# Kernel tuning notes

Hardware: AMD Instinct MI355X
Metric: run time of the kernel (lower is better)

Reference implementation:

```python
"""Hybrid parallel-branch decoder layer (Griffin-style gated merge of three mixers).

Inputs:
  x         (BATCH, SEQ, D_MODEL) float32 residual stream
  mem       (BATCH, MEM_LEN, D_MODEL) float32 fixed memory tokens
  positions (BATCH, SEQ) int32 absolute positions (rotary phase)
  per-layer parameters stacked along a leading DEPTH axis
Output:
  (BATCH, SEQ, D_MODEL) float32 residual stream after DEPTH layers.

Each layer: h = RMSNorm(x); one combined input projection of h feeds
  A) chunked causal gMLP spatial gating (chunks of 128, masked 128x128 per group)
  B) DeepSeek-style multi-head latent attention (low-rank q / kv, decoupled rotary key)
  C) 4-head cross-attention into the memory tokens
Each branch output is multiplied by a SiLU gate path of its own width, projected to
D_MODEL, merged with per-channel sigmoid gates computed from h, passed through one
output projection, RMSNorm-ed again (sandwich norm) and added to the residual.
"""
import jax, jax.numpy as jnp
from jax import lax
import numpy as np

D_MODEL = 2048
BATCH = 1
SEQ = 8192
DEPTH = 1

EPS = 1e-6
MEM_LEN = 256

CHUNK = 128
A_GROUP_DIM = 128
A_GROUPS = D_MODEL // A_GROUP_DIM
A_WIDTH = A_GROUPS * A_GROUP_DIM

QK_NOPE = 128
QK_ROPE = 64
V_DIM = 128
MLA_HEADS = D_MODEL // V_DIM
Q_LORA = 512
KV_LORA = 512
MLA_WIDTH = MLA_HEADS * V_DIM
QK_DIM = QK_NOPE + QK_ROPE
ROPE_THETA = 10000.0
Q_BLOCK = 128

MEM_HEADS = 4
MEM_HEAD_DIM = D_MODEL // MEM_HEADS
MEM_WIDTH = MEM_HEADS * MEM_HEAD_DIM

N_BRANCH = 3
BRANCH_WIDTH = D_MODEL

IN_SIZES = (A_WIDTH, A_WIDTH, A_WIDTH,
            Q_LORA, KV_LORA, QK_ROPE, MLA_WIDTH,
            MEM_WIDTH, MEM_WIDTH)
IN_TOTAL = int(sum(IN_SIZES))
IN_SPLITS = [int(o) for o in np.cumsum(IN_SIZES)[:-1]]


def rmsnorm(x, g):
    xf = x.astype(jnp.float32)
    xf = xf * lax.rsqrt(jnp.mean(xf * xf, axis=-1, keepdims=True) + EPS)
    return xf.astype(x.dtype) * g


def layernorm(x, g, b):
    xf = x.astype(jnp.float32)
    mu = jnp.mean(xf, axis=-1, keepdims=True)
    var = jnp.mean(jnp.square(xf - mu), axis=-1, keepdims=True)
    return ((xf - mu) * lax.rsqrt(var + EPS)).astype(x.dtype) * g + b


def rope_tables(positions):
    inv_freq = 1.0 / (ROPE_THETA ** (jnp.arange(0, QK_ROPE, 2, dtype=jnp.float32) / QK_ROPE))
    ang = positions.astype(jnp.float32)[..., None] * inv_freq
    return jnp.cos(ang), jnp.sin(ang)


def apply_rope(t, cos, sin):
    t1, t2 = jnp.split(t, 2, axis=-1)
    cos = cos.astype(t.dtype)
    sin = sin.astype(t.dtype)
    return jnp.concatenate([t1 * cos - t2 * sin, t2 * cos + t1 * sin], axis=-1)


def chunked_spatial_gating(u_raw, v_raw, ln_g, ln_b, w_s, b_s):
    B, S, _ = u_raw.shape
    u = jax.nn.gelu(u_raw)
    v = layernorm(jax.nn.gelu(v_raw), ln_g, ln_b)
    vc = v.reshape(B, S // CHUNK, CHUNK, A_GROUPS, A_GROUP_DIM)
    causal = jnp.tril(jnp.ones((CHUNK, CHUNK), dtype=w_s.dtype))
    ws = w_s * causal[None]
    sv = jnp.einsum('gts,bcsgd->bctgd', ws, vc) + b_s.T[None, None, :, :, None]
    return u * sv.reshape(B, S, A_WIDTH)


def latent_attention(c_q, c_kv, k_rope, cos, sin, q_norm_g, w_uq, kv_norm_g, w_ukv):
    B, S, _ = c_q.shape
    q = (rmsnorm(c_q, q_norm_g) @ w_uq).reshape(B, S, MLA_HEADS, QK_DIM)
    q_nope, q_pe = jnp.split(q, [QK_NOPE], axis=-1)
    q_pe = apply_rope(q_pe, cos[:, :, None, :], sin[:, :, None, :])
    q = jnp.concatenate([q_nope, q_pe], axis=-1)

    kv = (rmsnorm(c_kv, kv_norm_g) @ w_ukv).reshape(B, S, MLA_HEADS, QK_NOPE + V_DIM)
    k_nope, v = jnp.split(kv, [QK_NOPE], axis=-1)
    k_pe = apply_rope(k_rope, cos, sin)
    k_pe = jnp.broadcast_to(k_pe[:, :, None, :], (B, S, MLA_HEADS, QK_ROPE))
    k = jnp.concatenate([k_nope, k_pe], axis=-1)

    qh = q.transpose(0, 2, 1, 3)
    kh = k.transpose(0, 2, 1, 3)
    vh = v.transpose(0, 2, 1, 3)
    n_blk = S // Q_BLOCK
    q_blocks = qh.reshape(B, MLA_HEADS, n_blk, Q_BLOCK, QK_DIM).transpose(2, 0, 1, 3, 4)
    scale = QK_DIM ** -0.5
    key_pos = jnp.arange(S)

    def one_block(args):
        qi, bi = args
        s = jnp.einsum('bhqd,bhkd->bhqk', qi, kh).astype(jnp.float32) * scale
        q_pos = bi * Q_BLOCK + jnp.arange(Q_BLOCK)
        mask = key_pos[None, :] <= q_pos[:, None]
        s = jnp.where(mask[None, None], s, -1e30)
        p = jax.nn.softmax(s, axis=-1).astype(vh.dtype)
        return jnp.einsum('bhqk,bhkd->bhqd', p, vh)

    o = lax.map(one_block, (q_blocks, jnp.arange(n_blk)))
    return o.transpose(1, 0, 3, 2, 4).reshape(B, S, MLA_WIDTH)


def memory_attention(q_m, mem, mem_norm_g, w_mem_kv):
    B, S, _ = q_m.shape
    kv = rmsnorm(mem, mem_norm_g) @ w_mem_kv
    k_m, v_m = jnp.split(kv.reshape(B, MEM_LEN, 2, MEM_HEADS, MEM_HEAD_DIM), 2, axis=2)
    k_m, v_m = k_m[:, :, 0], v_m[:, :, 0]
    q = q_m.reshape(B, S, MEM_HEADS, MEM_HEAD_DIM)
    s = jnp.einsum('bshd,bmhd->bhsm', q, k_m).astype(jnp.float32) * (MEM_HEAD_DIM ** -0.5)
    p = jax.nn.softmax(s, axis=-1).astype(v_m.dtype)
    return jnp.einsum('bhsm,bmhd->bshd', p, v_m).reshape(B, S, MEM_WIDTH)


def hybrid_layer(x, mem, cos, sin, g_pre, w_in, a_ln_g, a_ln_b, a_w_s, a_b_s,
                 q_norm_g, w_uq, kv_norm_g, w_ukv, mem_norm_g, w_mem_kv,
                 w_gate, b_gate, w_branch, w_out, g_post):
    B, S, D = x.shape
    h = rmsnorm(x, g_pre)
    proj = h @ w_in
    u, v, z_a, c_q, c_kv, k_rope, z_b, q_m, z_m = jnp.split(proj, IN_SPLITS, axis=-1)

    y_a = chunked_spatial_gating(u, v, a_ln_g, a_ln_b, a_w_s, a_b_s) * jax.nn.silu(z_a)
    y_b = latent_attention(c_q, c_kv, k_rope, cos, sin, q_norm_g, w_uq, kv_norm_g, w_ukv) * jax.nn.silu(z_b)
    y_m = memory_attention(q_m, mem, mem_norm_g, w_mem_kv) * jax.nn.silu(z_m)

    y = jnp.stack([y_a, y_b, y_m], axis=2)
    p = jnp.einsum('bsnc,ncd->bsnd', y, w_branch)
    gates = jax.nn.sigmoid(h @ w_gate + b_gate).reshape(B, S, N_BRANCH, D)
    merged = jnp.sum(gates * p, axis=2)
    out = merged @ w_out
    return x + rmsnorm(out, g_post)


def setup_inputs(seed: int = 0) -> dict:
    key = jax.random.key(seed)
    ks = jax.random.split(key, 24)
    f32 = jnp.float32
    L, D = DEPTH, D_MODEL

    def w(k, shape, fan_in):
        return jax.random.normal(k, shape, f32) * (fan_in ** -0.5)

    def gain(k, shape):
        return 1.0 + 0.02 * jax.random.normal(k, shape, f32)

    def bias(k, shape):
        return 0.01 * jax.random.normal(k, shape, f32)

    return {
        "x": jax.random.normal(ks[0], (BATCH, SEQ, D), f32),
        "mem": jax.random.normal(ks[1], (BATCH, MEM_LEN, D), f32),
        "positions": jnp.broadcast_to(jnp.arange(SEQ, dtype=jnp.int32)[None], (BATCH, SEQ)),
        "g_pre": gain(ks[2], (L, D)),
        "w_in": w(ks[3], (L, D, IN_TOTAL), D),
        "a_ln_g": gain(ks[4], (L, A_WIDTH)),
        "a_ln_b": bias(ks[5], (L, A_WIDTH)),
        "a_w_s": w(ks[6], (L, A_GROUPS, CHUNK, CHUNK), CHUNK),
        "a_b_s": gain(ks[7], (L, A_GROUPS, CHUNK)),
        "q_norm_g": gain(ks[8], (L, Q_LORA)),
        "w_uq": w(ks[9], (L, Q_LORA, MLA_HEADS * QK_DIM), Q_LORA),
        "kv_norm_g": gain(ks[10], (L, KV_LORA)),
        "w_ukv": w(ks[11], (L, KV_LORA, MLA_HEADS * (QK_NOPE + V_DIM)), KV_LORA),
        "mem_norm_g": gain(ks[12], (L, D)),
        "w_mem_kv": w(ks[13], (L, D, 2 * MEM_WIDTH), D),
        "w_gate": w(ks[14], (L, D, N_BRANCH * D), D),
        "b_gate": bias(ks[15], (L, N_BRANCH * D)),
        "w_branch": w(ks[16], (L, N_BRANCH, BRANCH_WIDTH, D), BRANCH_WIDTH),
        "w_out": w(ks[17], (L, D, D), D),
        "g_post": gain(ks[18], (L, D)),
    }


def reference(x, mem, positions, g_pre, w_in, a_ln_g, a_ln_b, a_w_s, a_b_s,
              q_norm_g, w_uq, kv_norm_g, w_ukv, mem_norm_g, w_mem_kv,
              w_gate, b_gate, w_branch, w_out, g_post):
    cos, sin = rope_tables(positions)
    for l in range(DEPTH):
        x = hybrid_layer(x, mem, cos, sin, g_pre[l], w_in[l], a_ln_g[l], a_ln_b[l],
                         a_w_s[l], a_b_s[l], q_norm_g[l], w_uq[l], kv_norm_g[l], w_ukv[l],
                         mem_norm_g[l], w_mem_kv[l], w_gate[l], b_gate[l], w_branch[l],
                         w_out[l], g_post[l])
    return x
```

## Files before the change

### kernel.hip

```cpp
#include <hip/hip_runtime.h>
#include <hip/hip_cooperative_groups.h>
#include <cstdio>
#include <cstdint>
namespace cg = cooperative_groups;

#ifndef MK_SINGLE
#define MK_SINGLE 1
#endif

#define LAS __attribute__((address_space(3)))
typedef unsigned short bf16_t;
typedef short bf16x8 __attribute__((ext_vector_type(8)));
typedef short s16x4 __attribute__((ext_vector_type(4)));
typedef float f32x4 __attribute__((ext_vector_type(4)));
typedef float f32x2 __attribute__((ext_vector_type(2)));
typedef float f32x16 __attribute__((ext_vector_type(16)));
typedef unsigned u32x4 __attribute__((ext_vector_type(4)));
typedef unsigned u32x2 __attribute__((ext_vector_type(2)));

constexpr int S = 8192, D = 2048, ML = 256, NH = 16, DQK = 192, DV = 128;
constexpr int IN_TOTAL = 13376, NT_IN = 77;
constexpr float EPS = 1e-6f, LOG2E = 1.4426950408889634f;
constexpr float QSCALE = 0.07216878364870322f * 1.4426950408889634f;
constexpr float MSCALE = 0.04419417382415922f * 1.4426950408889634f;
// ... 86 lines not shown
#define PG8_SCHED __builtin_amdgcn_sched_barrier(0)
    Unit cur, nxt; int ui = 0;
    if (!S.next(0, cur)) return;
    f32x4 acc[2][2][4][2];
#pragma unroll
    for (int a = 0; a < 2; ++a)
#pragma unroll
        for (int b = 0; b < 2; ++b)
#pragma unroll
            for (int m = 0; m < 4; ++m)
#pragma unroll
                for (int n = 0; n < 2; ++n) acc[a][b][m][n] = (f32x4){0.f, 0.f, 0.f, 0.f};
    bf16x8 At[4][2], B0[2][2], B1[2][2];
    const char* cA = cur.A; const char* cB = cur.B;
#define PG8_KT(t) ((size_t)((t) & (nt - 1)) * kstep)
    PG8_STAGE(PG8_SB(0, 0), cB + PG8_KT(0), voffB); PG8_STAGE(PG8_SB(0, 1), cB + hstep + PG8_KT(0), voffB); PG8_STAGE(PG8_SA(0, 0), cA + PG8_KT(0), voffA); PG8_STAGE(PG8_SA(0, 1), cA + hstep + PG8_KT(0), voffA);
    if (wr == 1) PG8_BAR;
    PG8_WAIT_V(2); PG8_BAR;
    PG8_STAGE(PG8_SB(1, 0), cB + PG8_KT(1), voffB); PG8_STAGE(PG8_SA(1, 0), cA + PG8_KT(1), voffA); PG8_STAGE(PG8_SB(1, 1), cB + hstep + PG8_KT(1), voffB);
    PG8_WAIT_V(6); PG8_BAR;
    for (;;) {
        const bool has_next = S.next(ui + 1, nxt);
        const char* nA = has_next ? nxt.A : cA; const char* nB = has_next ? nxt.B : cB;
        for (int t = 0; t < nt; t += 2) {
            const bool last = (t == nt - 2);
            const char* a1 = cA + PG8_KT(t + 1);
            const char* a2 = (last ? nA : cA) + PG8_KT(t + 2); const char* b2 = (last ? nB : cB) + PG8_KT(t + 2);
            const char* a3 = (last ? nA : cA) + PG8_KT(t + 3); const char* b3 = (last ? nB : cB) + PG8_KT(t + 3);
            PG8_LDB(B0, 0, 0); PG8_LDB(B1, 0, 1); PG8_SCHED; PG8_LDA(At, 0, 0); PG8_STAGE(PG8_SA(1, 1), a1 + hstep, voffA);
            PG8_WAIT_V(8); PG8_WAIT_L(0); PG8_BAR; PG8_MMA(0, 0, At, B0); PG8_MMA(0, 1, At, B1); PG8_BAR; PG8_SCHED;
            PG8_LDA(At, 0, 1); PG8_STAGE(PG8_SB(0, 0), b2, voffB); PG8_STAGE(PG8_SB(0, 1), b2 + hstep, voffB); PG8_STAGE(PG8_SA(0, 0), a2, voffA);
            PG8_WAIT_V(8); PG8_WAIT_L(0); PG8_BAR; PG8_MMA(1, 0, At, B0); PG8_MMA(1, 1, At, B1); PG8_BAR; PG8_SCHED;
            PG8_LDB(B0, 1, 0); PG8_LDB(B1, 1, 1); PG8_SCHED; PG8_LDA(At, 1, 0); PG8_STAGE(PG8_SA(0, 1), a2 + hstep, voffA);
            PG8_WAIT_V(8); PG8_WAIT_L(0); PG8_BAR; PG8_MMA(0, 0, At, B0); PG8_MMA(0, 1, At, B1); PG8_BAR; PG8_SCHED;
            PG8_LDA(At, 1, 1); PG8_STAGE(PG8_SB(1, 0), b3, voffB); PG8_STAGE(PG8_SB(1, 1), b3 + hstep, voffB); PG8_STAGE(PG8_SA(1, 0), a3, voffA);
            PG8_WAIT_V(8); PG8_WAIT_L(0); PG8_BAR; PG8_MMA(1, 0, At, B0); PG8_MMA(1, 1, At, B1); PG8_BAR; PG8_SCHED;
        }
        if (wr == 0) PG8_BAR;
        E(acc, cur, wr, wc, fr, fq);
        if (!has_next) break;
        if (!E.keep_acc(cur)) {
#pragma unroll
        for (int a = 0; a < 2; ++a)
#pragma unroll
            for (int b = 0; b < 2; ++b)
#pragma unroll
// ... 203 lines not shown
        if (l < 48) { const int pm = 4 * x + (l & 3), pn = l >> 2; u.pm = pm; u.pn = pn; u.mode = M_QUP; u.A = (const char*)(ws + WS_CQ) + (size_t)pm * 256 * 512 * 2; u.B = (const char*)(ws + WS_WUQ) + (size_t)pn * 256 * 512 * 2; }
        else if (l < 112) { const int l2 = l - 48, pm = 4 * x + (l2 & 3), pn = l2 >> 2; u.pm = pm; u.pn = pn; u.mode = M_KVUP; u.A = (const char*)(ws + WS_CKV) + (size_t)pm * 256 * 512 * 2; u.B = (const char*)(ws + WS_WUKV) + (size_t)pn * 256 * 512 * 2; }
        else { const int l2 = l - 112, pm = 4 * x + (l2 & 3), h = l2 >> 2; u.pm = pm; u.pn = h; u.mode = M_MEMS; u.A = (const char*)(ws + WS_QMH) + ((size_t)h * S + pm * 256) * 512 * 2; u.B = (const char*)(ws + WS_KMH) + (size_t)h * ML * 512 * 2; }
        return true;
    }
};

struct EpiMulZ {
    __device__ __forceinline__ bool keep_acc(const Unit&) const { return false; }
    unsigned char* dout;
    __device__ __forceinline__ void operator()(f32x4 (&acc)[2][2][4][2], const Unit& u, int wr, int wc, int fr, int fq) const {
        bf16_t* Z = (bf16_t*)dout + (size_t)S * D; const int row0 = u.pm * 256, cb = u.pn * 256;
        EPI_LOOP_BEGIN
            bf16_t* p = Z + (size_t)(row0 + rt) * D + cb + ct; float z[8]; unpack8(*(const u32x4*)p, z);
#pragma unroll
            for (int j = 0; j < 8; ++j) v[j] *= z[j];
            *(u32x4*)p = pack8(v);
        EPI_LOOP_END
    }
};
struct SchedP3b {
    const unsigned char* ws; int G, c;
    __device__ __forceinline__ bool next(int i, Unit& u) const {
        if (i >= 1 || c >= 256) return false;
        const int l = c >> 3, pm = 4 * (c & 7) + (l & 3), hn = l >> 2, h = hn >> 1; u.pm = pm; u.pn = hn; u.mode = M_MULZ;
        u.A = (const char*)(ws + WS_P) + ((size_t)h * S + pm * 256) * 256 * 2; u.B = (const char*)(ws + WS_VMT) + (size_t)hn * 256 * 256 * 2; return true;
    }
};

struct EpiP4 {
    unsigned char* ws;
    __device__ __forceinline__ bool keep_acc(const Unit& u) const { return u.mode != M_BR2; }
    __device__ __forceinline__ void operator()(f32x4 (&acc)[2][2][4][2], const Unit& u, int wr, int wc, int fr, int fq) const {
        const int n = u.mode - M_BR0, row0 = u.pm * 256, cb = u.pn * 256;
        const bf16_t* G = (const bf16_t*)(ws + WS_G) + (size_t)n * D; bf16_t* MG = (bf16_t*)(ws + WS_MERGED); constexpr float GMIN = 9.094947e-13f;
#pragma unroll
        for (int ai = 0; ai < 2; ++ai) {
            u32x4 ga[4][2], gb[4][2];
#pragma unroll
            for (int m = 0; m < 4; ++m)
#pragma unroll
                for (int bj = 0; bj < 2; ++bj) { const size_t r = (size_t)(row0 + ai * 128 + wr * 64 + m * 16 + fr); const bf16_t* gp = G + r * 3 * D + cb + bj * 128 + wc * 32 + 8 * fq;
                    ga[m][bj] = *(const u32x4*)gp; if (n < 2) gb[m][bj] = *(const u32x4*)(gp + D); }
#pragma unroll
            for (int m = 0; m < 4; ++m)
#pragma unroll
                for (int bj = 0; bj < 2; ++bj) { float g[8]; unpack8(ga[m][bj], g);
                    if (n < 2) { float gn[8]; unpack8(gb[m][bj], gn);
// ... 106 lines not shown
          {P.in[15], (bf16_t*)(ws + WS_WIN), nullptr, D, 6144, 53 * 256, MAP_ID, 1.f},
          {P.in[10], (bf16_t*)(ws + WS_WUQ), P.in[9], 512, 3072, 0, MAP_UQ, QSCALE},
          {P.in[12], (bf16_t*)(ws + WS_WUKV), P.in[11], 512, 4096, 0, MAP_ID, 1.f},
          {P.in[14], (bf16_t*)(ws + WS_WMEM), nullptr, D, 4096, 0, MAP_ID, 1.f}};
      constexpr int NT0 = 32 * (IN_TOTAL / 64) + 32 * 96 + 8 * 48 + 8 * 64 + 32 * 64;
      wconv_run(seg, NT0, gw, NGW, scr, lane); }
    { u32x4* z = (u32x4*)((bf16_t*)(ws + WS_WIN) + (size_t)7232 * D); const int n16 = 192 * D * 2 / 16;
      for (int i = vcu * NTHREADS + tid; i < n16; i += G * NTHREADS) z[i] = (u32x4){0u, 0u, 0u, 0u}; }
    const int gwr = gw >= 416 ? gw - 416 : gw + NGW - 416;
    for (int m = gwr; m < S + ML; m += NGW) {
        if (m < S) rms_row_to_bf16(P.in[0] + (size_t)m * D, P.in[3], (bf16_t*)(ws + WS_H) + (size_t)m * D, lane);
        else rms_row_to_bf16(P.in[1] + (size_t)(m - S) * D, P.in[13], (bf16_t*)(ws + WS_MEMN) + (size_t)(m - S) * D, lane);
    }
    { const int* pos = (const int*)P.in[2]; f32x2* CS = (f32x2*)(ws + WS_CS);
      for (int e = vcu * NTHREADS + tid; e < S * 32; e += G * NTHREADS) { const int row = e >> 5, i = e & 31;
          const double inv = exp2(-(double)i * (13.287712379549449 / 32.0));
          const float invf = (float)inv; const float angf = (float)pos[row] * invf;
          const double a = (double)angf; const double k = rint(a * 0.15915494309189535); const float r = (float)(a - k * 6.283185307179586);
          CS[e] = (f32x2){__cosf(r), __sinf(r)}; } }
    { const float* w = P.in[7]; bf16_t* o = (bf16_t*)(ws + WS_WSM);
      for (int e = vcu * NTHREADS + tid; e < 16 * 128 * 128 / 2; e += G * NTHREADS) { const int idx = e * 2, t = (idx >> 7) & 127, s = idx & 127;
          const float a = s <= t ? w[idx] : 0.f, b = (s + 1) <= t ? w[idx + 1] : 0.f; ((unsigned*)o)[e] = cvt_pk_bf16(a, b); } }
}
__device__ __forceinline__ void phase_wconv2(const Ptrs& P, LAS unsigned char* lds, int vcu, int G, int lane, int wave) {
    unsigned char* ws = P.ws; LAS float* scr = (LAS float*)(lds + wave * 16384);
    const int gw = vcu * NWAVES + wave, NGW = G * NWAVES;
    const WSeg seg[4] = {
        {P.in[17], (bf16_t*)(ws + WS_WBR), nullptr, D, D, 0, MAP_ID, 1.f},
        {P.in[17] + (size_t)D * D, (bf16_t*)(ws + WS_WBR), nullptr, D, D, D, MAP_ID, 1.f},
        {P.in[17] + (size_t)2 * D * D, (bf16_t*)(ws + WS_WBR), nullptr, D, D, 2 * D, MAP_ID, 1.f},
        {P.in[18], (bf16_t*)(ws + WS_WOUT), nullptr, D, D, 0, MAP_ID, 1.f}};
    wconv_run(seg, 4 * 32 * 32, gw, NGW, scr, lane);
}

namespace att {
constexpr int NW = 8, QBLK = 32, KVBLK = 64, QB = 256;
constexpr int SHM_V = KVBLK * DV * 2, SHM_K = KVBLK * DQK * 2;
constexpr float THR = 6.f;
#define SBAR() __builtin_amdgcn_sched_barrier(0)
#define KSWZ(row, colB) ((row) * 384 + ((colB) ^ ((((row) >> 1) & 7) << 4)))
__device__ __forceinline__ int v_st(int k, int c) { const int kk = (k & ~0xC) | ((k & 4) << 1) | ((k & 8) >> 1); return ((kk >> 3) * 4 + (c >> 5)) * 512 + ((kk & 7) * 32 + (c & 31)) * 2; }
__device__ __forceinline__ int v_rd_base(int lane) { return ((lane & 3) << 3) | (((lane >> 2) & 3) << 6) | (((lane >> 4) & 1) << 5) | (((lane >> 5) & 1) << 8); }
constexpr int v_rd_off(int d0, int ks, int half) { return d0 * 512 + ks * 4096 + half * 2048; }
__device__ __forceinline__ int crow(int r, int hi) { return (r & 3) + 8 * (r >> 2) + 4 * hi; }
__device__ __forceinline__ void mask_tile(f32x16& p0, f32x16& p1, int dq) {
    const float NEG = -__builtin_inff();
#pragma unroll
    for (int r = 0; r < 16; ++r) { const int c = (r & 3) + 8 * (r >> 2); if (dq - c < 0) p0[r] = NEG; if (dq - c - 32 < 0) p1[r] = NEG; }
}
// ... 70 lines not shown
    int kis = 0, vis = 0, kq = 0, vp = 0;
#define ROTK(x) ((x) == 2 * SHM_K ? 0 : (x) + SHM_K)
#define ROTV(x) ((x) == 3 * SHM_V ? 0 : (x) + SHM_V)
#define DMA_TILE(t) do { const char* kt_ = (const char*)Kh + (size_t)(t) * SHM_K; const char* vt_ = (const char*)Vh + (size_t)(t) * SHM_V; \
        _Pragma("unroll") for (int j_ = 0; j_ < 3; ++j_) glds16(kt_ + kso[j_], (unsigned)__builtin_amdgcn_readfirstlane(lds0 + OFF3_K + kis + (wid * 3 + j_) * 1024)); \
        _Pragma("unroll") for (int j_ = 0; j_ < 2; ++j_) glds16(vt_ + vso[j_], (unsigned)__builtin_amdgcn_readfirstlane(lds0 + OFF3_V + vis + (wid * 2 + j_) * 1024)); \
        kis = ROTK(kis); vis = ROTV(vis); } while (0)
#define END_M() asm volatile("s_waitcnt vmcnt(0) lgkmcnt(0)\n\ts_barrier" ::: "memory")
#define END_V() asm volatile("s_waitcnt lgkmcnt(0)\n\ts_barrier" ::: "memory")
    int ko[4];
#pragma unroll
    for (int dd = 0; dd < 4; ++dd) ko[dd] = KSWZ(r32, (dd * 16 + hi * 8) * 2);
    const LAS char* vbb = (const LAS char*)lds + OFF3_V + v_rd_base(lane);
    DMA_TILE(0); DMA_TILE(1);
    bf16x8 qr[12];
#pragma unroll
    for (int d0 = 0; d0 < 12; ++d0) qr[d0] = *reinterpret_cast<const bf16x8*>(Qh + (size_t)(P0 + wid * QBLK + r32) * DQK + d0 * 16 + hi * 8);
#define RESC(a) do { if (__any((a) < 1.f)) { if (hi == 0) al_l[r32] = (a); asm volatile("s_waitcnt lgkmcnt(0)" ::: "memory"); \
        _Pragma("unroll") for (int d_ = 0; d_ < 4; ++d_) _Pragma("unroll") for (int r = 0; r < 16; ++r) o[d_][r] *= al_l[crow(r, hi)]; } } while (0)
    f32x16 p0, p1; float mn, al; bf16x8 pa0, pa1, pa2, pa3;
    END_M();
    if (lag) END_V();
    for (int i = 0; i < NT; ++i) {
        const char* kb_ = K_lds + kq; bf16x8 ka[8], kb2[8];
#define KLOAD(dst, blk) do { _Pragma("unroll") for (int dd = 0; dd < 4; ++dd) { const char* a = kb_ + ko[dd] + (blk) * 128; dst[2 * dd] = *reinterpret_cast<const bf16x8*>(a); dst[2 * dd + 1] = *reinterpret_cast<const bf16x8*>(a + 32 * 384); } } while (0)
#define KMMA(srcf, blk) do { _Pragma("unroll") for (int dd = 0; dd < 4; ++dd) { p0 = __builtin_amdgcn_mfma_f32_32x32x16_bf16(srcf[2 * dd], qr[(blk) * 4 + dd], p0, 0, 0, 0); p1 = __builtin_amdgcn_mfma_f32_32x32x16_bf16(srcf[2 * dd + 1], qr[(blk) * 4 + dd], p1, 0, 0, 0); } } while (0)
        SBAR();
        { _Pragma("unroll") for (int dd = 0; dd < 2; ++dd) { const char* a = kb_ + ko[dd]; ka[2 * dd] = *reinterpret_cast<const bf16x8*>(a); ka[2 * dd + 1] = *reinterpret_cast<const bf16x8*>(a + 32 * 384); } }
        SBAR();
        if (i >= 1) { pv_tile2(o, vbb + vp, pa0, pa1, pa2, pa3); vp = ROTV(vp); }
        SBAR();
        { p0 = f32x16{}; p1 = f32x16{};
          { _Pragma("unroll") for (int dd = 2; dd < 4; ++dd) { const char* a = kb_ + ko[dd]; ka[2 * dd] = *reinterpret_cast<const bf16x8*>(a); ka[2 * dd + 1] = *reinterpret_cast<const bf16x8*>(a + 32 * 384); } }
          KLOAD(kb2, 1); SBAR(); KMMA(ka, 0); SBAR(); KLOAD(ka, 2); SBAR(); KMMA(kb2, 1); SBAR(); KMMA(ka, 2);
#undef KLOAD
#undef KMMA
          kq = ROTK(kq); }
        END_M();
        if (i + 2 < NT) DMA_TILE(i + 2);
        SBAR();
        { const int kb_ = i * KVBLK; if (kb_ + KVBLK - 1 > qlo) mask_tile(p0, p1, qm - kb_); }
        partialSM(p0, p1, m_reg, mn, al); RESC(al);
        finishSM(p0, p1, al, l_reg, pa0, pa1, pa2, pa3);
        END_V();
    }
    SBAR(); pv_tile2(o, vbb + vp, pa0, pa1, pa2, pa3);
    if (!lag) END_V();
    if (hi == 0) li_l[r32] = l_reg; asm volatile("s_waitcnt lgkmcnt(0)" ::: "memory");
    float rli[16];
#pragma unroll
    for (int r = 0; r < 16; ++r) rli[r] = fast_rcp(li_l[crow(r, hi)]);
    __syncthreads();
    bf16_t* stg = (bf16_t*)lds + wid * 4096;
#pragma unroll
    for (int r = 0; r < 16; ++r) { const int orow = crow(r, hi);
#pragma unroll
        for (int d0 = 0; d0 < 4; ++d0) { const float v = o[d0][r] * rli[r]; const float vn = __shfl_xor(v, 1);
// ... 6 lines not shown
#pragma unroll
        for (int j = 0; j < 8; ++j) a[j] *= z[j];
        *(u32x4*)p = pack8(a); }
    __syncthreads();
#undef ROTK
#undef ROTV
#undef DMA_TILE
#undef END_M
#undef END_V
#undef RESC
}

struct MixRegs { u32x4 vq[4]; f32x2 mrq[4]; u32x4 uq[4], zq[4]; };
__device__ __forceinline__ void mixer_issue(unsigned char* ws, int chunk, int g, const int tid, MixRegs& R) {
    const int wid = __builtin_amdgcn_readfirstlane(tid >> 6), lane = tid & 63; const int rb = wid & 3, dh = wid >> 2;
    const bf16_t* Vg = (const bf16_t*)(ws + WS_VG); const f32x2* VMR = (const f32x2*)(ws + WS_VMR); const bf16_t* Ug = (const bf16_t*)(ws + WS_UG); const bf16_t* Za = (const bf16_t*)(ws + WS_ZA);
    const int sr = tid >> 4, sc = (tid & 15) * 8; const int row0 = chunk * 128, col0 = g * 128;
#pragma unroll
    for (int q = 0; q < 4; ++q) { const int s = q * 32 + sr; R.vq[q] = *(const u32x4*)(Vg + (size_t)(row0 + s) * D + col0 + sc); R.mrq[q] = VMR[row0 + s]; }
#pragma unroll
    for (int i = 0; i < 4; ++i) { const int id = lane + 64 * i, tr = id >> 3, ch = id & 7, t = rb * 32 + tr; const size_t off = (size_t)(row0 + t) * D + col0 + dh * 64 + ch * 8;
        R.uq[i] = *(const u32x4*)(Ug + off); R.zq[i] = *(const u32x4*)(Za + off); }
}
__device__ __forceinline__ void mixer_block(unsigned char* ws, const float* ln_g, const float* ln_b, const float* b_s, int chunk, int g, char* lds, const int tid, const MixRegs& R) {
    const int wid = __builtin_amdgcn_readfirstlane(tid >> 6), lane = tid & 63, r32 = lane & 31, hi = lane >> 5;
    const int rb = wid & 3, dh = wid >> 2;
    const int sr = tid >> 4, sc = (tid & 15) * 8; const int row0 = chunk * 128, col0 = g * 128;
    bf16_t* Ug = (bf16_t*)(ws + WS_UG); float bsq[4];
#pragma unroll
    for (int i = 0; i < 4; ++i) { const int id = lane + 64 * i, tr = id >> 3; bsq[i] = b_s[g * 128 + rb * 32 + tr]; }
    float lg[8], lb[8];
#pragma unroll
    for (int j = 0; j < 8; ++j) { lg[j] = ln_g[col0 + sc + j]; lb[j] = ln_b[col0 + sc + j]; }
#pragma unroll
    for (int q = 0; q < 4; ++q) { const f32x2 mr = R.mrq[q]; float v[8];
        unpack8(R.vq[q], v);
#pragma unroll
        for (int j = 0; j < 8; ++j) v[j] = (v[j] - mr.x) * mr.y * lg[j] + lb[j];
        *(u32x4*)(lds + (q >> 1) * SHM_V + v_st((q & 1) * 32 + sr, sc)) = pack8(v); }
    const bf16_t* Wm = (const bf16_t*)(ws + WS_WSM) + ((size_t)g * 128 + rb * 32 + r32) * 128;
    bf16x8 wa[2][4];
#pragma unroll
    for (int kt = 0; kt < 2; ++kt)
#pragma unroll
        for (int ks = 0; ks < 4; ++ks) wa[kt][ks] = *(const bf16x8*)(Wm + kt * 64 + ks * 16 + hi * 8);
    __syncthreads();
    const int vb0 = (int)(uintptr_t)lds + v_rd_base(lane);
    f32x16 o0 = {}, o1 = {};
    if (dh == 0) {
        { bf16x8 pa0 = wa[0][0], pa1 = wa[0][1], pa2 = wa[0][2], pa3 = wa[0][3]; PV_D0(o0, 0, 0); PV_D0(o1, 0, 1); }
        if (rb >= 2) { bf16x8 pa0 = wa[1][0], pa1 = wa[1][1], pa2 = wa[1][2], pa3 = wa[1][3]; PV_D0(o0, SHM_V, 0); PV_D0(o1, SHM_V, 1); }
    } else {
        { bf16x8 pa0 = wa[0][0], pa1 = wa[0][1], pa2 = wa[0][2], pa3 = wa[0][3]; PV_D0(o0, 0, 2); PV_D0(o1, 0, 3); }
        if (rb >= 2) { bf16x8 pa0 = wa[1][0], pa1 = wa[1][1], pa2 = wa[1][2], pa3 = wa[1][3]; PV_D0(o0, SHM_V, 2); PV_D0(o1, SHM_V, 3); }
    }
    float* stg = (float*)(lds + 2 * SHM_V) + wid * 2048;
#pragma unroll
    for (int r = 0; r < 16; ++r) { const int tr = crow(r, hi); stg[tr * 64 + r32] = o0[r]; stg[tr * 64 + 32 + r32] = o1[r]; }
    asm volatile("s_waitcnt lgkmcnt(0)" ::: "memory");
#pragma unroll
    for (int i = 0; i < 4; ++i) { const int id = lane + 64 * i, tr = id >> 3, ch = id & 7, t = rb * 32 + tr; const float bs = bsq[i];
        const size_t off = (size_t)(row0 + t) * D + col0 + dh * 64 + ch * 8;
        const f32x4 s0 = *(const f32x4*)(stg + tr * 64 + ch * 8), s1 = *(const f32x4*)(stg + tr * 64 + ch * 8 + 4);
        float u[8], z[8], y[8]; unpack8(R.uq[i], u); unpack8(R.zq[i], z);
#pragma unroll
        for (int j = 0; j < 4; ++j) { y[j] = u[j] * (s0[j] + bs) * z[j]; y[4 + j] = u[4 + j] * (s1[j] + bs) * z[4 + j]; }
        *(u32x4*)(Ug + off) = pack8(y); }
    __syncthreads();
}
#undef SBAR
}


#define XB_TMO      128
#define XB_XCNT(j)  (256  + 64 * (j))
#define XB_XSUB(j)  (1280 + 64 * (j))
#define XB_XGEN(j)  (2304 + 64 * (j))
#define XB_TOP      3328
#define XB_TOPGEN   3392
#define XCD_BAR_WORDS 3456
#define XB_SPIN_CAP (1u << 22)
__device__ __forceinline__ unsigned xb_ld(unsigned* p)              { return __hip_atomic_load(p, __ATOMIC_RELAXED, __HIP_MEMORY_SCOPE_AGENT); }
__device__ __forceinline__ unsigned xb_add(unsigned* p, unsigned v) { return __hip_atomic_fetch_add(p, v, __ATOMIC_RELAXED, __HIP_MEMORY_SCOPE_AGENT); }
__device__ __forceinline__ unsigned xb_xcc_id() { return (unsigned)__builtin_amdgcn_s_getreg((3 << 11) | 20) & 0xFu; }
// ... 35 lines not shown
        } else {
            XB_SPIN(xb_ld(&bar[XB_XGEN(x)]) == gen, bar);
            __builtin_amdgcn_fence(__ATOMIC_ACQUIRE, "agent");
            asm volatile("s_waitcnt vmcnt(0)" ::: "memory");
        }
    }
    __syncthreads();
}

typedef const __attribute__((address_space(4))) Ptrs* KargPtr;
#define PHASE_ENV() KargPtr kp_ = (KargPtr)__builtin_amdgcn_kernarg_segment_ptr(); asm volatile("" : "+s"(kp_)); \
    const int wave = wave0_; int lane = (int)__builtin_amdgcn_mbcnt_hi(~0u, __builtin_amdgcn_mbcnt_lo(~0u, 0u)); asm volatile("" : "+v"(lane)); const int tid = wave * 64 + lane; \
    int G = gridDim.x, c = blockIdx.x; asm volatile("" : "+s"(G), "+s"(c)); const int vcu = (G % 8 == 0) ? (c % 8) * (G / 8) + c / 8 : c; \
    unsigned char* ws = kp_->ws; unsigned char* dout = (unsigned char*)kp_->out; (void)lane; (void)wave; (void)vcu; (void)ws; (void)dout
__global__ void __launch_bounds__(NTHREADS, 2) hybrid_fwd(Ptrs Punused) {
    extern __shared__ __attribute__((aligned(16))) unsigned char lds_raw[];
    LAS unsigned char* lds = (LAS unsigned char*)lds_raw;
    const int wave0_ = __builtin_amdgcn_readfirstlane((int)threadIdx.x >> 6);
    int lo, hi; { KargPtr k0 = (KargPtr)__builtin_amdgcn_kernarg_segment_ptr(); lo = k0->ph_lo; hi = k0->ph_hi; }
#define IN(k) (lo <= (k) && (k) < hi)
#if MK_SINGLE
    volatile LAS unsigned* bst_ = (volatile LAS unsigned*)(lds + BARST_OFF);
    { if ((int)threadIdx.x == 0) { bst_[0] = 0u; bst_[1] = 0u; KargPtr k0 = (KargPtr)__builtin_amdgcn_kernarg_segment_ptr(); (void)xb_add(&((unsigned*)k0->ws)[XB_XCNT(xb_xcc_id())], 1u); } __syncthreads(); }
#define SEAM(k) do { if (IN(k) && IN((k) + 1)) { PHASE_ENV(); if (kp_->use_cg) cg::this_grid().sync(); else xcd_barrier((unsigned*)ws, bst_, tid); } } while (0)
#else
#define SEAM(k) do { } while (0)
#endif
    if (IN(0)) { PHASE_ENV(); Ptrs P; { const __attribute__((address_space(4))) unsigned long long* s_ = (const __attribute__((address_space(4))) unsigned long long*)kp_; unsigned long long* d_ = (unsigned long long*)&P; _Pragma("unroll") for (int i_ = 0; i_ < (int)(sizeof(Ptrs) / 8); ++i_) d_[i_] = s_[i_]; } phase0(P, lds, vcu, G, tid, lane, wave); }
    SEAM(0);
    if (IN(1)) { PHASE_ENV(); SchedP1 Sc{ws, G, c}; EpiP1 E{ws, dout, kp_->in[16]}; pg8::gemm_phase<2048>(lds, Sc, E, tid); }
    SEAM(1);
    if (IN(2)) { PHASE_ENV();
        { const f32x2* st = (const f32x2*)(ws + WS_VST); f32x2* mr = (f32x2*)(ws + WS_VMR);
          for (int row = c * 32 + (tid >> 4); row < S; row += G * 32) { const int sub = tid & 15;
              const f32x2 p0 = st[(size_t)sub * S + row], p1 = st[(size_t)(sub + 16) * S + row]; float s1 = p0.x + p1.x, s2 = p0.y + p1.y;
#pragma unroll
              for (int o = 1; o < 16; o <<= 1) { s1 += __shfl_xor(s1, o); s2 += __shfl_xor(s2, o); }
              const float mean = s1 * (1.f / D); const float var = fmaxf(s2 * (1.f / D) - mean * mean, 0.f); if (sub == 0) mr[row] = (f32x2){mean, 1.0f / sqrtf(var + EPS)}; } }
        SchedP2 Sc{ws, G, c}; EpiP2 E{ws, (LAS float*)(lds + XCH_OFF)}; pg8::gemm_phase<512>(lds, Sc, E, tid);
    }
    SEAM(2);
    if (IN(3)) {
        { PHASE_ENV(); if (vcu < 256) { const int h = vcu >> 4, x = vcu & 15;
            const bf16_t* Qh = (const bf16_t*)(ws + WS_QB) + (size_t)h * S * DQK; const bf16_t* Kh = (const bf16_t*)(ws + WS_KB) + (size_t)h * S * DQK; const bf16_t* Vh = (const bf16_t*)(ws + WS_VB) + (size_t)h * S * DV;
            bf16_t* ZY = (bf16_t*)dout + h * DV;
            att::attn_block3(Qh, Kh, Vh, ZY, (31 - x) * 256, (char*)lds_raw, tid); att::attn_block3(Qh, Kh, Vh, ZY, x * 256, (char*)lds_raw, tid); } }
        { PHASE_ENV(); SchedP3b Sc{ws, G, c}; EpiMulZ E{dout}; pg8::gemm_phase<256>(lds, Sc, E, tid); }
        { PHASE_ENV(); const float* lng = kp_->in[5]; const float* lnb = kp_->in[6]; const float* bs = kp_->in[8];
            att::MixRegs ra, rb;
            if (vcu < 1024) att::mixer_issue(ws, vcu >> 4, vcu & 15, tid, ra);
            for (int it = vcu; it < 1024; it += 2 * G) {
                const int it1 = it + G, it2 = it + 2 * G;
                if (it1 < 1024) att::mixer_issue(ws, it1 >> 4, it1 & 15, tid, rb);
                att::mixer_block(ws, lng, lnb, bs, it >> 4, it & 15, (char*)lds_raw, tid, ra);
                if (it1 >= 1024) break;
                if (it2 < 1024) att::mixer_issue(ws, it2 >> 4, it2 & 15, tid, ra);
                att::mixer_block(ws, lng, lnb, bs, it1 >> 4, it1 & 15, (char*)lds_raw, tid, rb);
            } }
        { PHASE_ENV(); Ptrs P; { const __attribute__((address_space(4))) unsigned long long* s_ = (const __attribute__((address_space(4))) unsigned long long*)kp_; unsigned long long* d_ = (unsigned long long*)&P; _Pragma("unroll") for (int i_ = 0; i_ < (int)(sizeof(Ptrs) / 8); ++i_) d_[i_] = s_[i_]; } phase_wconv2(P, lds, vcu, G, lane, wave); }
    }
    SEAM(3);
    if (IN(4)) { PHASE_ENV(); SchedP4 Sc{ws, dout, G, c}; EpiP4 E{ws}; pg8::gemm_phase<2048>(lds, Sc, E, tid); }
    SEAM(4);
    if (IN(5)) { PHASE_ENV(); SchedP5 Sc{ws, G, c}; EpiP5 E{ws, (float*)dout}; pg8::gemm_phase<2048>(lds, Sc, E, tid); }
    SEAM(5);
    if (IN(6)) { PHASE_ENV();
        const float* st = (const float*)(ws + WS_OST); const float* x = kp_->in[0]; const float* gp = kp_->in[19]; float* outp = (float*)dout;
        for (int row = vcu * NWAVES + wave; row < S; row += G * NWAVES) {
            float s = lane < 32 ? st[(size_t)lane * S + row] : 0.f; s = wave_sum(s);
            const float rs = 1.0f / sqrtf(s * (1.f / D) + EPS);
            const f32x4* xr = (const f32x4*)(x + (size_t)row * D); f32x4* orow = (f32x4*)(outp + (size_t)row * D); const f32x4* gr = (const f32x4*)gp; const u32x4* ob = (const u32x4*)((const bf16_t*)(ws + WS_MP) + (size_t)row * D);
#pragma unroll
            for (int j = 0; j < 4; ++j) { const int q = 64 * j + lane; float a[8]; unpack8(ob[q], a); const f32x4 x0 = xr[2 * q], x1 = xr[2 * q + 1], g0 = gr[2 * q], g1 = gr[2 * q + 1];
                orow[2 * q] = x0 + (f32x4){a[0], a[1], a[2], a[3]} * rs * g0; orow[2 * q + 1] = x1 + (f32x4){a[4], a[5], a[6], a[7]} * rs * g1; }
        }
    }
#undef IN
#undef SEAM
}

extern "C" void kernel_launch(void* const* d_in, const int* in_sizes, int n_in, void* d_out, int out_size, void* d_ws, size_t ws_size, hipStream_t stream) {
    static int grid = 0;
// ... 25 lines not shown
```

Baseline: 1.358 ms.

## Split phase 3 across workgroups: attention on 224, gMLP mixer and MulZ on 32

New measurement: 1.358 ms, median of 2. Within noise of the previous version (-0.0%).

```diff
diff --git a/kernel.hip b/kernel.hip
--- a/kernel.hip
+++ b/kernel.hip
@@ -132,6 +132,7 @@
     for (;;) {
         const bool has_next = S.next(ui + 1, nxt);
         const char* nA = has_next ? nxt.A : cA; const char* nB = has_next ? nxt.B : cB;
+#pragma unroll 1
         for (int t = 0; t < nt; t += 2) {
             const bool last = (t == nt - 2);
             const char* a1 = cA + PG8_KT(t + 1);
@@ -381,8 +382,8 @@
 struct SchedP3b {
     const unsigned char* ws; int G, c;
     __device__ __forceinline__ bool next(int i, Unit& u) const {
-        if (i >= 1 || c >= 256) return false;
-        const int l = c >> 3, pm = 4 * (c & 7) + (l & 3), hn = l >> 2, h = hn >> 1; u.pm = pm; u.pn = hn; u.mode = M_MULZ;
+        const int L = i * G + c; if (L >= 256) return false;
+        const int pm = L >> 3, hn = L & 7, h = hn >> 1; u.pm = pm; u.pn = hn; u.mode = M_MULZ;
         u.A = (const char*)(ws + WS_P) + ((size_t)h * S + pm * 256) * 256 * 2; u.B = (const char*)(ws + WS_VMT) + (size_t)hn * 256 * 256 * 2; return true;
     }
 };
@@ -535,9 +536,9 @@
       for (int e = vcu * NTHREADS + tid; e < 16 * 128 * 128 / 2; e += G * NTHREADS) { const int idx = e * 2, t = (idx >> 7) & 127, s = idx & 127;
           const float a = s <= t ? w[idx] : 0.f, b = (s + 1) <= t ? w[idx + 1] : 0.f; ((unsigned*)o)[e] = cvt_pk_bf16(a, b); } }
 }
-__device__ __forceinline__ void phase_wconv2(const Ptrs& P, LAS unsigned char* lds, int vcu, int G, int lane, int wave) {
+__device__ __forceinline__ void phase_wconv2(const Ptrs& P, LAS unsigned char* lds, int wg0, int nwg, int lane, int wave) {
     unsigned char* ws = P.ws; LAS float* scr = (LAS float*)(lds + wave * 16384);
-    const int gw = vcu * NWAVES + wave, NGW = G * NWAVES;
+    const int gw = wg0 * NWAVES + wave, NGW = nwg * NWAVES;
     const WSeg seg[4] = {
         {P.in[17], (bf16_t*)(ws + WS_WBR), nullptr, D, D, 0, MAP_ID, 1.f},
         {P.in[17] + (size_t)D * D, (bf16_t*)(ws + WS_WBR), nullptr, D, D, D, MAP_ID, 1.f},
@@ -654,17 +655,14 @@
     END_M();
     if (lag) END_V();
     for (int i = 0; i < NT; ++i) {
-        const char* kb_ = K_lds + kq; bf16x8 ka[8], kb2[8];
-#define KLOAD(dst, blk) do { _Pragma("unroll") for (int dd = 0; dd < 4; ++dd) { const char* a = kb_ + ko[dd] + (blk) * 128; dst[2 * dd] = *reinterpret_cast<const bf16x8*>(a); dst[2 * dd + 1] = *reinterpret_cast<const bf16x8*>(a + 32 * 384); } } while (0)
-#define KMMA(srcf, blk) do { _Pragma("unroll") for (int dd = 0; dd < 4; ++dd) { p0 = __builtin_amdgcn_mfma_f32_32x32x16_bf16(srcf[2 * dd], qr[(blk) * 4 + dd], p0, 0, 0, 0); p1 = __builtin_amdgcn_mfma_f32_32x32x16_bf16(srcf[2 * dd + 1], qr[(blk) * 4 + dd], p1, 0, 0, 0); } } while (0)
-        SBAR();
-        { _Pragma("unroll") for (int dd = 0; dd < 2; ++dd) { const char* a = kb_ + ko[dd]; ka[2 * dd] = *reinterpret_cast<const bf16x8*>(a); ka[2 * dd + 1] = *reinterpret_cast<const bf16x8*>(a + 32 * 384); } }
+        const char* kb_ = K_lds + kq; bf16x8 ka[6], kb2[6];
+#define KLOAD(dst, bt) do { _Pragma("unroll") for (int e = 0; e < 3; ++e) { const int d0 = 3 * (bt) + e; const char* a = kb_ + ko[d0 & 3] + (d0 >> 2) * 128; dst[2 * e] = *reinterpret_cast<const bf16x8*>(a); dst[2 * e + 1] = *reinterpret_cast<const bf16x8*>(a + 32 * 384); } } while (0)
+#define KMMA(srcf, bt) do { _Pragma("unroll") for (int e = 0; e < 3; ++e) { p0 = __builtin_amdgcn_mfma_f32_32x32x16_bf16(srcf[2 * e], qr[3 * (bt) + e], p0, 0, 0, 0); p1 = __builtin_amdgcn_mfma_f32_32x32x16_bf16(srcf[2 * e + 1], qr[3 * (bt) + e], p1, 0, 0, 0); } } while (0)
         SBAR();
         if (i >= 1) { pv_tile2(o, vbb + vp, pa0, pa1, pa2, pa3); vp = ROTV(vp); }
         SBAR();
         { p0 = f32x16{}; p1 = f32x16{};
-          { _Pragma("unroll") for (int dd = 2; dd < 4; ++dd) { const char* a = kb_ + ko[dd]; ka[2 * dd] = *reinterpret_cast<const bf16x8*>(a); ka[2 * dd + 1] = *reinterpret_cast<const bf16x8*>(a + 32 * 384); } }
-          KLOAD(kb2, 1); SBAR(); KMMA(ka, 0); SBAR(); KLOAD(ka, 2); SBAR(); KMMA(kb2, 1); SBAR(); KMMA(ka, 2);
+          KLOAD(ka, 0); SBAR(); KLOAD(kb2, 1); SBAR(); KMMA(ka, 0); SBAR(); KLOAD(ka, 2); SBAR(); KMMA(kb2, 1); SBAR(); KLOAD(kb2, 3); SBAR(); KMMA(ka, 2); SBAR(); KMMA(kb2, 3);
 #undef KLOAD
 #undef KMMA
           kq = ROTK(kq); }
@@ -717,44 +715,47 @@
     for (int i = 0; i < 4; ++i) { const int id = lane + 64 * i, tr = id >> 3, ch = id & 7, t = rb * 32 + tr; const size_t off = (size_t)(row0 + t) * D + col0 + dh * 64 + ch * 8;
         R.uq[i] = *(const u32x4*)(Ug + off); R.zq[i] = *(const u32x4*)(Za + off); }
 }
-__device__ __forceinline__ void mixer_block(unsigned char* ws, const float* ln_g, const float* ln_b, const float* b_s, int chunk, int g, char* lds, const int tid, const MixRegs& R) {
+struct MixInv { float bsq[4], lg[8], lb[8]; bf16x8 wa[2][4]; };
+__device__ __forceinline__ void mixer_inv(unsigned char* ws, const float* ln_g, const float* ln_b, const float* b_s, int g, const int tid, MixInv& I) {
+    const int wid = __builtin_amdgcn_readfirstlane(tid >> 6), lane = tid & 63, r32 = lane & 31, hi = lane >> 5; const int rb = wid & 3;
+    const int sc = (tid & 15) * 8, col0 = g * 128;
+#pragma unroll
+    for (int i = 0; i < 4; ++i) { const int id = lane + 64 * i, tr = id >> 3; I.bsq[i] = b_s[g * 128 + rb * 32 + tr]; }
+#pragma unroll
+    for (int j = 0; j < 8; ++j) { I.lg[j] = ln_g[col0 + sc + j]; I.lb[j] = ln_b[col0 + sc + j]; }
+    const bf16_t* Wm = (const bf16_t*)(ws + WS_WSM) + ((size_t)g * 128 + rb * 32 + r32) * 128;
+#pragma unroll
+    for (int kt = 0; kt < 2; ++kt)
+#pragma unroll
+        for (int ks = 0; ks < 4; ++ks) I.wa[kt][ks] = *(const bf16x8*)(Wm + kt * 64 + ks * 16 + hi * 8);
+}
+__device__ __forceinline__ void mixer_block(unsigned char* ws, int chunk, int g, char* lds, const int tid, const MixRegs& R, const MixInv& I) {
     const int wid = __builtin_amdgcn_readfirstlane(tid >> 6), lane = tid & 63, r32 = lane & 31, hi = lane >> 5;
     const int rb = wid & 3, dh = wid >> 2;
     const int sr = tid >> 4, sc = (tid & 15) * 8; const int row0 = chunk * 128, col0 = g * 128;
-    bf16_t* Ug = (bf16_t*)(ws + WS_UG); float bsq[4];
-#pragma unroll
-    for (int i = 0; i < 4; ++i) { const int id = lane + 64 * i, tr = id >> 3; bsq[i] = b_s[g * 128 + rb * 32 + tr]; }
-    float lg[8], lb[8];
-#pragma unroll
-    for (int j = 0; j < 8; ++j) { lg[j] = ln_g[col0 + sc + j]; lb[j] = ln_b[col0 + sc + j]; }
+    bf16_t* Ug = (bf16_t*)(ws + WS_UG);
 #pragma unroll
     for (int q = 0; q < 4; ++q) { const f32x2 mr = R.mrq[q]; float v[8];
         unpack8(R.vq[q], v);
 #pragma unroll
-        for (int j = 0; j < 8; ++j) v[j] = (v[j] - mr.x) * mr.y * lg[j] + lb[j];
+        for (int j = 0; j < 8; ++j) v[j] = (v[j] - mr.x) * mr.y * I.lg[j] + I.lb[j];
         *(u32x4*)(lds + (q >> 1) * SHM_V + v_st((q & 1) * 32 + sr, sc)) = pack8(v); }
-    const bf16_t* Wm = (const bf16_t*)(ws + WS_WSM) + ((size_t)g * 128 + rb * 32 + r32) * 128;
-    bf16x8 wa[2][4];
-#pragma unroll
-    for (int kt = 0; kt < 2; ++kt)
-#pragma unroll
-        for (int ks = 0; ks < 4; ++ks) wa[kt][ks] = *(const bf16x8*)(Wm + kt * 64 + ks * 16 + hi * 8);
     __syncthreads();
     const int vb0 = (int)(uintptr_t)lds + v_rd_base(lane);
     f32x16 o0 = {}, o1 = {};
     if (dh == 0) {
-        { bf16x8 pa0 = wa[0][0], pa1 = wa[0][1], pa2 = wa[0][2], pa3 = wa[0][3]; PV_D0(o0, 0, 0); PV_D0(o1, 0, 1); }
-        if (rb >= 2) { bf16x8 pa0 = wa[1][0], pa1 = wa[1][1], pa2 = wa[1][2], pa3 = wa[1][3]; PV_D0(o0, SHM_V, 0); PV_D0(o1, SHM_V, 1); }
+        { bf16x8 pa0 = I.wa[0][0], pa1 = I.wa[0][1], pa2 = I.wa[0][2], pa3 = I.wa[0][3]; PV_D0(o0, 0, 0); PV_D0(o1, 0, 1); }
+        if (rb >= 2) { bf16x8 pa0 = I.wa[1][0], pa1 = I.wa[1][1], pa2 = I.wa[1][2], pa3 = I.wa[1][3]; PV_D0(o0, SHM_V, 0); PV_D0(o1, SHM_V, 1); }
     } else {
-        { bf16x8 pa0 = wa[0][0], pa1 = wa[0][1], pa2 = wa[0][2], pa3 = wa[0][3]; PV_D0(o0, 0, 2); PV_D0(o1, 0, 3); }
-        if (rb >= 2) { bf16x8 pa0 = wa[1][0], pa1 = wa[1][1], pa2 = wa[1][2], pa3 = wa[1][3]; PV_D0(o0, SHM_V, 2); PV_D0(o1, SHM_V, 3); }
+        { bf16x8 pa0 = I.wa[0][0], pa1 = I.wa[0][1], pa2 = I.wa[0][2], pa3 = I.wa[0][3]; PV_D0(o0, 0, 2); PV_D0(o1, 0, 3); }
+        if (rb >= 2) { bf16x8 pa0 = I.wa[1][0], pa1 = I.wa[1][1], pa2 = I.wa[1][2], pa3 = I.wa[1][3]; PV_D0(o0, SHM_V, 2); PV_D0(o1, SHM_V, 3); }
     }
     float* stg = (float*)(lds + 2 * SHM_V) + wid * 2048;
 #pragma unroll
     for (int r = 0; r < 16; ++r) { const int tr = crow(r, hi); stg[tr * 64 + r32] = o0[r]; stg[tr * 64 + 32 + r32] = o1[r]; }
     asm volatile("s_waitcnt lgkmcnt(0)" ::: "memory");
 #pragma unroll
-    for (int i = 0; i < 4; ++i) { const int id = lane + 64 * i, tr = id >> 3, ch = id & 7, t = rb * 32 + tr; const float bs = bsq[i];
+    for (int i = 0; i < 4; ++i) { const int id = lane + 64 * i, tr = id >> 3, ch = id & 7, t = rb * 32 + tr; const float bs = I.bsq[i];
         const size_t off = (size_t)(row0 + t) * D + col0 + dh * 64 + ch * 8;
         const f32x4 s0 = *(const f32x4*)(stg + tr * 64 + ch * 8), s1 = *(const f32x4*)(stg + tr * 64 + ch * 8 + 4);
         float u[8], z[8], y[8]; unpack8(R.uq[i], u); unpack8(R.zq[i], z);
@@ -836,7 +837,7 @@
 #if MK_SINGLE
     volatile LAS unsigned* bst_ = (volatile LAS unsigned*)(lds + BARST_OFF);
     { if ((int)threadIdx.x == 0) { bst_[0] = 0u; bst_[1] = 0u; KargPtr k0 = (KargPtr)__builtin_amdgcn_kernarg_segment_ptr(); (void)xb_add(&((unsigned*)k0->ws)[XB_XCNT(xb_xcc_id())], 1u); } __syncthreads(); }
-#define SEAM(k) do { if (IN(k) && IN((k) + 1)) { PHASE_ENV(); if (kp_->use_cg) cg::this_grid().sync(); else xcd_barrier((unsigned*)ws, bst_, tid); } } while (0)
+#define SEAM(k) do { if (IN(k) && IN((k) + 1)) { PHASE_ENV(); if ((k) == 0 && kp_->use_cg) cg::this_grid().sync(); else xcd_barrier((unsigned*)ws, bst_, tid); } } while (0)
 #else
 #define SEAM(k) do { } while (0)
 #endif
@@ -855,23 +856,28 @@
     }
     SEAM(2);
     if (IN(3)) {
-        { PHASE_ENV(); if (vcu < 256) { const int h = vcu >> 4, x = vcu & 15;
+        { PHASE_ENV();
+          if (c < 224) { const int v2 = (c & 7) * 28 + (c >> 3), h = v2 / 14, b = v2 - h * 14;
             const bf16_t* Qh = (const bf16_t*)(ws + WS_QB) + (size_t)h * S * DQK; const bf16_t* Kh = (const bf16_t*)(ws + WS_KB) + (size_t)h * S * DQK; const bf16_t* Vh = (const bf16_t*)(ws + WS_VB) + (size_t)h * S * DV;
             bf16_t* ZY = (bf16_t*)dout + h * DV;
-            att::attn_block3(Qh, Kh, Vh, ZY, (31 - x) * 256, (char*)lds_raw, tid); att::attn_block3(Qh, Kh, Vh, ZY, x * 256, (char*)lds_raw, tid); } }
-        { PHASE_ENV(); SchedP3b Sc{ws, G, c}; EpiMulZ E{dout}; pg8::gemm_phase<256>(lds, Sc, E, tid); }
-        { PHASE_ENV(); const float* lng = kp_->in[5]; const float* lnb = kp_->in[6]; const float* bs = kp_->in[8];
-            att::MixRegs ra, rb;
-            if (vcu < 1024) att::mixer_issue(ws, vcu >> 4, vcu & 15, tid, ra);
-            for (int it = vcu; it < 1024; it += 2 * G) {
-                const int it1 = it + G, it2 = it + 2 * G;
-                if (it1 < 1024) att::mixer_issue(ws, it1 >> 4, it1 & 15, tid, rb);
-                att::mixer_block(ws, lng, lnb, bs, it >> 4, it & 15, (char*)lds_raw, tid, ra);
+            const int qa = b == 0 ? 30 : b < 3 ? 29 - b : b < 10 ? 28 - b : b == 10 ? 31 : b == 11 ? 29 : b == 12 ? 26 : 18;
+            const int qc = b < 10 ? 36 - qa : b == 10 ? 2 : b == 11 ? 3 : b == 12 ? 5 : 10;
+            const int qd = b == 10 ? 0 : b == 11 ? 1 : b == 12 ? 4 : 7;
+            att::attn_block3(Qh, Kh, Vh, ZY, qa * 256, (char*)lds_raw, tid); att::attn_block3(Qh, Kh, Vh, ZY, qc * 256, (char*)lds_raw, tid);
+            if (b >= 10) att::attn_block3(Qh, Kh, Vh, ZY, qd * 256, (char*)lds_raw, tid); } }
+        { PHASE_ENV(); if (c >= 224) { SchedP3b Sc{ws, 32, c - 224}; EpiMulZ E{dout}; pg8::gemm_phase<256>(lds, Sc, E, tid); } }
+        { PHASE_ENV(); if (c >= 224) { const int mw = c - 224; const float* lng = kp_->in[5]; const float* lnb = kp_->in[6]; const float* bs = kp_->in[8];
+            att::MixRegs ra, rb; att::MixInv inv;
+            att::mixer_issue(ws, mw >> 4, mw & 15, tid, ra); att::mixer_inv(ws, lng, lnb, bs, mw & 15, tid, inv);
+            for (int it = mw; it < 1024; it += 64) {
+                const int it1 = it + 32, it2 = it + 64;
+                if (it1 < 1024) att::mixer_issue(ws, it1 >> 4, mw & 15, tid, rb);
+                att::mixer_block(ws, it >> 4, mw & 15, (char*)lds_raw, tid, ra, inv);
                 if (it1 >= 1024) break;
-                if (it2 < 1024) att::mixer_issue(ws, it2 >> 4, it2 & 15, tid, ra);
-                att::mixer_block(ws, lng, lnb, bs, it1 >> 4, it1 & 15, (char*)lds_raw, tid, rb);
-            } }
-        { PHASE_ENV(); Ptrs P; { const __attribute__((address_space(4))) unsigned long long* s_ = (const __attribute__((address_space(4))) unsigned long long*)kp_; unsigned long long* d_ = (unsigned long long*)&P; _Pragma("unroll") for (int i_ = 0; i_ < (int)(sizeof(Ptrs) / 8); ++i_) d_[i_] = s_[i_]; } phase_wconv2(P, lds, vcu, G, lane, wave); }
+                if (it2 < 1024) att::mixer_issue(ws, it2 >> 4, mw & 15, tid, ra);
+                att::mixer_block(ws, it1 >> 4, mw & 15, (char*)lds_raw, tid, rb, inv);
+            } } }
+        { PHASE_ENV(); Ptrs P; { const __attribute__((address_space(4))) unsigned long long* s_ = (const __attribute__((address_space(4))) unsigned long long*)kp_; unsigned long long* d_ = (unsigned long long*)&P; _Pragma("unroll") for (int i_ = 0; i_ < (int)(sizeof(Ptrs) / 8); ++i_) d_[i_] = s_[i_]; } if (c < 224) phase_wconv2(P, lds, c, 224, lane, wave); }
     }
     SEAM(3);
     if (IN(4)) { PHASE_ENV(); SchedP4 Sc{ws, dout, G, c}; EpiP4 E{ws}; pg8::gemm_phase<2048>(lds, Sc, E, tid); }
```
